# Kernel optimization log

Measured on AMD Instinct MI355X. Metric: run time of the kernel, lower is better.

The kernel has to match this reference:

```python
import jax
import jax.numpy as jnp
from jax import lax
import numpy as np

D_MODEL = 1024
BATCH = 4
SEQ = 8192
DEPTH = 2

MLA_HEADS = 8
MLA_Q_LORA = 384
MLA_KV_LORA = 256
MLA_NOPE_DIM = 64
MLA_ROPE_DIM = 32
MLA_V_DIM = 64
MLA_WIDTH = MLA_HEADS * MLA_V_DIM
ATTN_Q_BLOCK = 128

LRU_WIDTH = 512
LRU_BLOCKS = 8
LRU_BLOCK_DIM = LRU_WIDTH // LRU_BLOCKS
LRU_CONV_WIDTH = 4
LRU_C = 8.0

RET_HEADS = 8
RET_KEY_DIM = 64
RET_VAL_DIM = 64
RET_WIDTH = RET_HEADS * RET_VAL_DIM
RET_CHUNK = 128

N_BRANCHES = 3
BRANCH_WIDTH = 512
ROPE_BASE = 10000.0
LN_EPS = 1e-5
RMS_EPS = 1e-6
DEEPNORM_ALPHA = (2 * DEPTH) ** 0.25
DEEPNORM_BETA = (8 * DEPTH) ** -0.25

IN_SIZES = (MLA_Q_LORA, MLA_KV_LORA, MLA_ROPE_DIM, MLA_WIDTH,
            LRU_WIDTH, LRU_WIDTH,
            RET_HEADS * RET_KEY_DIM, RET_HEADS * RET_KEY_DIM, RET_WIDTH, RET_WIDTH,
            N_BRANCHES * D_MODEL)
IN_COLS = sum(IN_SIZES)
IN_SPLITS = tuple(int(s) for s in np.cumsum(IN_SIZES)[:-1])


def _layer_norm(x, g, b):
    xf = x.astype(jnp.float32)
    mu = jnp.mean(xf, -1, keepdims=True)
    var = jnp.mean(jnp.square(xf - mu), -1, keepdims=True)
    return ((xf - mu) * lax.rsqrt(var + LN_EPS) * g + b).astype(x.dtype)


def _rms_norm(x, g):
    xf = x.astype(jnp.float32)
    return (xf * lax.rsqrt(jnp.mean(jnp.square(xf), -1, keepdims=True) + RMS_EPS) * g).astype(x.dtype)


def _rope(x, pos):
    half = x.shape[-1] // 2
    inv_freq = ROPE_BASE ** (-jnp.arange(half, dtype=jnp.float32) / half)
    ang = pos.astype(jnp.float32)[:, :, None, None] * inv_freq
    cos, sin = jnp.cos(ang), jnp.sin(ang)
    x1 = x[..., :half].astype(jnp.float32)
    x2 = x[..., half:].astype(jnp.float32)
    return jnp.concatenate([x1 * cos - x2 * sin, x2 * cos + x1 * sin], -1).astype(x.dtype)


def _causal_block_attention(q, k, v, scale):
    B, S, H, dq = q.shape
    nb = S // ATTN_Q_BLOCK
    q_blocks = q.reshape(B, nb, ATTN_Q_BLOCK, H, dq).transpose(1, 0, 2, 3, 4)
    starts = jnp.arange(nb, dtype=jnp.int32) * ATTN_Q_BLOCK
    key_idx = jnp.arange(S, dtype=jnp.int32)

    def one_block(args):
        qb, s0 = args
        s = jnp.einsum('bqhd,bkhd->bhqk', qb, k).astype(jnp.float32) * scale
        q_idx = s0 + jnp.arange(ATTN_Q_BLOCK, dtype=jnp.int32)
        mask = key_idx[None, :] <= q_idx[:, None]
        p = jax.nn.softmax(jnp.where(mask, s, -jnp.inf), axis=-1).astype(v.dtype)
        return jnp.einsum('bhqk,bkhd->bqhd', p, v)

    out = lax.map(one_block, (q_blocks, starts))
    return out.transpose(1, 0, 2, 3, 4).reshape(B, S, H, v.shape[-1])


def _mla(q_lat, kv_lat, k_pe, pos, q_norm, w_uq, kv_norm, w_ukv):
    B, S, _ = q_lat.shape
    q = jnp.einsum('bsr,re->bse', _rms_norm(q_lat, q_norm), w_uq)
    q = q.reshape(B, S, MLA_HEADS, MLA_NOPE_DIM + MLA_ROPE_DIM)
    q = jnp.concatenate([q[..., :MLA_NOPE_DIM], _rope(q[..., MLA_NOPE_DIM:], pos)], -1)
    kv = jnp.einsum('bsr,re->bse', _rms_norm(kv_lat, kv_norm), w_ukv)
    kv = kv.reshape(B, S, MLA_HEADS, MLA_NOPE_DIM + MLA_V_DIM)
    k_nope, v = kv[..., :MLA_NOPE_DIM], kv[..., MLA_NOPE_DIM:]
    k_rot = jnp.broadcast_to(_rope(k_pe[:, :, None, :], pos), (B, S, MLA_HEADS, MLA_ROPE_DIM))
    k = jnp.concatenate([k_nope, k_rot], -1)
    o = _causal_block_attention(q, k, v, (MLA_NOPE_DIM + MLA_ROPE_DIM) ** -0.5)
    return o.reshape(B, S, MLA_WIDTH)


def _rglru(u, conv_w, conv_b, w_r, b_r, w_i, b_i, lam):
    B, S, W = u.shape
    xc = lax.conv_general_dilated(u, conv_w[:, None, :], window_strides=(1,),
                                  padding=[(LRU_CONV_WIDTH - 1, 0)],
                                  dimension_numbers=('NWC', 'WIO', 'NWC'),
                                  feature_group_count=W) + conv_b
    xh = xc.reshape(B, S, LRU_BLOCKS, LRU_BLOCK_DIM)
    r = jax.nn.sigmoid(jnp.einsum('bshi,hij->bshj', xh, w_r) + b_r.reshape(LRU_BLOCKS, LRU_BLOCK_DIM)).reshape(B, S, W)
    gi = jax.nn.sigmoid(jnp.einsum('bshi,hij->bshj', xh, w_i) + b_i.reshape(LRU_BLOCKS, LRU_BLOCK_DIM)).reshape(B, S, W)
    log_a = -LRU_C * r.astype(jnp.float32) * jax.nn.softplus(-lam.astype(jnp.float32))
    a = jnp.exp(log_a)
    b = jnp.sqrt(-jnp.expm1(2.0 * log_a)) * (gi * xc).astype(jnp.float32)

    def combine(left, right):
        a1, b1 = left
        a2, b2 = right
        return a1 * a2, a2 * b1 + b2

    _, h = lax.associative_scan(combine, (a, b), axis=1)
    return h.astype(u.dtype)


def _retention(q, k, v, pos, gn_g):
    B, S, _ = q.shape
    H, C = RET_HEADS, RET_CHUNK
    N = S // C
    q = _rope(q.reshape(B, S, H, RET_KEY_DIM), pos)
    k = _rope(k.reshape(B, S, H, RET_KEY_DIM), pos) * (RET_KEY_DIM ** -0.5)
    v = v.reshape(B, S, H, RET_VAL_DIM)
    log_gamma = jnp.log1p(-jnp.exp2(-5.0 - jnp.arange(H, dtype=jnp.float32)))
    idx = jnp.arange(C, dtype=jnp.float32)
    diff = idx[:, None] - idx[None, :]
    decay = jnp.where(diff[None] >= 0, jnp.exp(diff[None] * log_gamma[:, None, None]), 0.0)
    qc = q.reshape(B, N, C, H, RET_KEY_DIM)
    kc = k.reshape(B, N, C, H, RET_KEY_DIM)
    vc = v.reshape(B, N, C, H, RET_VAL_DIM)
    scores = jnp.einsum('bnihd,bnjhd->bnhij', qc, kc) * decay.astype(q.dtype)
    inner = jnp.einsum('bnhij,bnjhe->bnihe', scores, vc)
    k_w = jnp.exp((C - 1.0 - idx)[:, None] * log_gamma[None, :])
    chunk_kv = jnp.einsum('bnjhd,bnjhe->bnhde', kc * k_w[:, :, None].astype(k.dtype), vc).astype(jnp.float32)
    chunk_decay = jnp.exp(C * log_gamma)[None, :, None, None]

    def step(state, kv_n):
        return chunk_decay * state + kv_n, state

    _, prev = lax.scan(step, jnp.zeros((B, H, RET_KEY_DIM, RET_VAL_DIM), jnp.float32),
                       jnp.moveaxis(chunk_kv, 1, 0))
    prev = jnp.moveaxis(prev, 0, 1).astype(q.dtype)
    q_w = jnp.exp((idx + 1.0)[:, None] * log_gamma[None, :])
    cross = jnp.einsum('bnihd,bnhde->bnihe', qc * q_w[:, :, None].astype(q.dtype), prev)
    o = (inner + cross).reshape(B, S, H, RET_VAL_DIM).astype(jnp.float32)
    mu = jnp.mean(o, -1, keepdims=True)
    var = jnp.mean(jnp.square(o - mu), -1, keepdims=True)
    o = (o - mu) * lax.rsqrt(var + LN_EPS) * gn_g.reshape(H, RET_VAL_DIM)
    return o.reshape(B, S, RET_WIDTH).astype(v.dtype)


def setup_inputs(seed: int = 0) -> dict:
    key = jax.random.key(seed)
    ks = jax.random.split(key, 20)
    f32 = jnp.float32

    def nrm(k, shape, scale):
        return jax.random.normal(k, shape, f32) * scale

    x = nrm(ks[0], (BATCH, SEQ, D_MODEL), 1.0)
    positions = (jnp.arange(SEQ, dtype=jnp.int32)[None, :]
                 + jax.random.randint(ks[1], (BATCH, 1), 0, 1024, dtype=jnp.int32))
    w_in = nrm(ks[2], (DEPTH, D_MODEL, IN_COLS), D_MODEL ** -0.5)
    b_merge = nrm(ks[3], (DEPTH, N_BRANCHES * D_MODEL), 0.02)
    mla_q_norm = 1.0 + nrm(ks[4], (DEPTH, MLA_Q_LORA), 0.02)
    mla_w_uq = nrm(ks[5], (DEPTH, MLA_Q_LORA, MLA_HEADS * (MLA_NOPE_DIM + MLA_ROPE_DIM)), MLA_Q_LORA ** -0.5)
    mla_kv_norm = 1.0 + nrm(ks[6], (DEPTH, MLA_KV_LORA), 0.02)
    mla_w_ukv = nrm(ks[7], (DEPTH, MLA_KV_LORA, MLA_HEADS * (MLA_NOPE_DIM + MLA_V_DIM)), MLA_KV_LORA ** -0.5)
    lru_conv_w = nrm(ks[8], (DEPTH, LRU_CONV_WIDTH, LRU_WIDTH), LRU_CONV_WIDTH ** -0.5)
    lru_conv_b = nrm(ks[9], (DEPTH, LRU_WIDTH), 0.02)
    lru_w_r = nrm(ks[10], (DEPTH, LRU_BLOCKS, LRU_BLOCK_DIM, LRU_BLOCK_DIM), LRU_BLOCK_DIM ** -0.5)
    lru_b_r = nrm(ks[11], (DEPTH, LRU_WIDTH), 0.02)
    lru_w_i = nrm(ks[12], (DEPTH, LRU_BLOCKS, LRU_BLOCK_DIM, LRU_BLOCK_DIM), LRU_BLOCK_DIM ** -0.5)
    lru_b_i = nrm(ks[13], (DEPTH, LRU_WIDTH), 0.02)
    a_c = jax.random.uniform(ks[14], (DEPTH, LRU_WIDTH), f32, minval=0.9, maxval=0.999)
    a0 = a_c ** (1.0 / LRU_C)
    lru_lambda = jnp.log(a0) - jnp.log1p(-a0)
    ret_gn_g = 1.0 + nrm(ks[15], (DEPTH, RET_WIDTH), 0.02)
    w_branch = nrm(ks[16], (DEPTH, N_BRANCHES, BRANCH_WIDTH, D_MODEL), BRANCH_WIDTH ** -0.5 * DEEPNORM_BETA)
    w_out = nrm(ks[17], (DEPTH, D_MODEL, D_MODEL), D_MODEL ** -0.5 * DEEPNORM_BETA)
    ln_g = 1.0 + nrm(ks[18], (DEPTH, D_MODEL), 0.02)
    ln_b = nrm(ks[19], (DEPTH, D_MODEL), 0.02)
    return {'x': x, 'positions': positions, 'w_in': w_in, 'b_merge': b_merge,
            'mla_q_norm': mla_q_norm, 'mla_w_uq': mla_w_uq, 'mla_kv_norm': mla_kv_norm, 'mla_w_ukv': mla_w_ukv,
            'lru_conv_w': lru_conv_w, 'lru_conv_b': lru_conv_b, 'lru_w_r': lru_w_r, 'lru_b_r': lru_b_r,
            'lru_w_i': lru_w_i, 'lru_b_i': lru_b_i, 'lru_lambda': lru_lambda, 'ret_gn_g': ret_gn_g,
            'w_branch': w_branch, 'w_out': w_out, 'ln_g': ln_g, 'ln_b': ln_b}


def reference(x, positions, w_in, b_merge, mla_q_norm, mla_w_uq, mla_kv_norm, mla_w_ukv,
              lru_conv_w, lru_conv_b, lru_w_r, lru_b_r, lru_w_i, lru_b_i, lru_lambda, ret_gn_g,
              w_branch, w_out, ln_g, ln_b):
    B, S, _ = x.shape
    for l in range(DEPTH):
        z = jnp.einsum('bsd,de->bse', x, w_in[l])
        (q_lat, kv_lat, k_pe, g_mla, lru_u, g_lru,
         r_q, r_k, r_v, g_ret, merge_logits) = jnp.split(z, IN_SPLITS, axis=-1)
        y_mla = _mla(q_lat, kv_lat, k_pe, positions, mla_q_norm[l], mla_w_uq[l],
                     mla_kv_norm[l], mla_w_ukv[l]) * jax.nn.silu(g_mla)
        y_lru = _rglru(lru_u, lru_conv_w[l], lru_conv_b[l], lru_w_r[l], lru_b_r[l],
                       lru_w_i[l], lru_b_i[l], lru_lambda[l]) * jax.nn.silu(g_lru)
        y_ret = _retention(r_q, r_k, r_v, positions, ret_gn_g[l]) * jax.nn.silu(g_ret)
        gates = jax.nn.sigmoid(merge_logits + b_merge[l]).reshape(B, S, N_BRANCHES, D_MODEL)
        mixed = (gates[:, :, 0] * jnp.einsum('bse,ed->bsd', y_mla, w_branch[l, 0])
                 + gates[:, :, 1] * jnp.einsum('bse,ed->bsd', y_lru, w_branch[l, 1])
                 + gates[:, :, 2] * jnp.einsum('bse,ed->bsd', y_ret, w_branch[l, 2]))
        out = jnp.einsum('bsd,de->bse', mixed, w_out[l])
        x = _layer_norm(DEEPNORM_ALPHA * x + out, ln_g[l], ln_b[l])
    return x
```

## Files before the change

kernel.hip:

```cpp
#include <hip/hip_runtime.h>
#include <hip/hip_cooperative_groups.h>
#include <cstdio>
#include <cstdint>
namespace cg = cooperative_groups;
namespace pg8 {
#define PG8_LAS __attribute__((address_space(3)))
typedef unsigned short bf16_t;
typedef short bf16x8 __attribute__((ext_vector_type(8)));
typedef float f32x4 __attribute__((ext_vector_type(4)));
typedef unsigned u32x4 __attribute__((ext_vector_type(4)));
constexpr int BM = 256, BK = 64, HALF = 128, HTB = HALF * BK * 2  , STAGE_BYTES = 8 * HTB, NXCD = 8, WGM = 8;

__host__ __device__ __forceinline__ int lds_byte(int r, int c) { const int st = (r >> 4) * 2 + (c >> 5), rr = r & 15, cc = c & 31, ob = rr * 64 + cc * 2; return st * 1024 + (ob ^ (((ob >> 9) & 1) << 5)); }
__host__ __device__ __forceinline__ void stage_rc(int b, int& R, int& C) { const int st = b / 1024, sb = b % 1024, swz = sb ^ (((sb >> 9) & 1) << 5); R = (st >> 1) * 16 + swz / 64; C = (st & 1) * 32 + (swz % 64) / 2; }
__host__ __device__ __forceinline__ int perm32(int rho) { const int n = rho >> 4, i = rho & 15; return 8 * (i >> 2) + 4 * n + (i & 3); }

struct Unit { int pm, pn; };
struct Gemm { const bf16_t* A; const bf16_t* Bt; int M, N, K; };

struct StaticOrder {
    int nM, nN, nwg, G, c;
    __host__ __device__ void init(int M, int N, int G_, int c_) { nM = M / BM; nN = N / BM; nwg = nM * nN; G = G_; c = c_; }
    __host__ __device__ bool next(int i, Unit& u) const {
        const long L = (long)i * G + c; if (L >= nwg) return false;
// ... 117 lines not shown
#undef PG8_SA
#undef PG8_SB
#undef PG8_STAGE
#undef PG8_LDA
#undef PG8_LDB
#undef PG8_MMA
#undef PG8_WAIT_V
#undef PG8_WAIT_L
#undef PG8_BAR
#undef PG8_SCHED
}
}
typedef unsigned short bf16_t;
typedef short bf16x8 __attribute__((ext_vector_type(8)));
typedef short s16x4 __attribute__((ext_vector_type(4)));
typedef float f32x4 __attribute__((ext_vector_type(4)));
typedef float f32x2 __attribute__((ext_vector_type(2)));
typedef float f32x16 __attribute__((ext_vector_type(16)));
typedef unsigned u32x4 __attribute__((ext_vector_type(4)));
typedef unsigned u32x2 __attribute__((ext_vector_type(2)));
#define DI __device__ __forceinline__

constexpr int NB = 4, S = 8192, M = NB * S, DEPTH = 2;
constexpr size_t MiB = (size_t)1 << 20;
constexpr size_t W_IN = 0;
constexpr size_t W_G = W_IN + (size_t)4352 * 1024 * 2;
constexpr size_t W_UQ = W_G + (size_t)3072 * 1024 * 2;
constexpr size_t W_UKV = W_UQ + (size_t)768 * 512 * 2;
constexpr size_t W_B = W_UKV + (size_t)1024 * 256 * 2;
constexpr size_t W_O3 = W_B + (size_t)3 * 1024 * 512 * 2;
constexpr size_t W_LRU = W_O3 + (size_t)1024 * 3072 * 2;
constexpr size_t W_LAYER = W_LRU + (size_t)8 * 2 * 64 * 64 * 2;
static_assert(2 * W_LAYER <= 52 * MiB, "weights");
constexpr size_t WS_W = 0;
constexpr size_t WS_SSQ = 52 * MiB;
constexpr size_t WS_SSKV = 53 * MiB;
constexpr size_t WS_LRUS = 54 * MiB;
constexpr size_t WS_LNST = 55 * MiB;
constexpr size_t WS_BAR = 59 * MiB;
constexpr size_t WS_CKV = 60 * MiB;
constexpr size_t WS_XB = 92 * MiB;
constexpr size_t WS_ZQ = 156 * MiB;
constexpr size_t WS_GLRU = 188 * MiB;
constexpr size_t WS_RQ = 220 * MiB;
constexpr size_t WS_ZKV = 252 * MiB;
constexpr size_t WS_GMLA = 268 * MiB;
constexpr size_t WS_LRUU = 300 * MiB;
constexpr size_t WS_RK = 332 * MiB;
constexpr size_t WS_RV = 364 * MiB;
constexpr size_t WS_GRET = 396 * MiB;
constexpr size_t WS_KF = 428 * MiB;
constexpr size_t WS_V = 476 * MiB;
constexpr size_t WS_GP = 252 * MiB;
constexpr size_t WS_MIX = 444 * MiB;
constexpr size_t WS_END = 508 * MiB;
constexpr int LDS_BYTES = 136 * 1024;
#ifndef PHM
#define PHM 0xFFFF
#endif
constexpr float L2_10000 = 13.287712379549449f;
constexpr float C2Q = 0.14724444602590306f;

struct Params { const float* in[20]; float* out; unsigned char* ws; };
typedef const Params __attribute__((address_space(4)))* PP;

DI float bf2f(bf16_t v) { return __uint_as_float(((unsigned)v) << 16); }
DI unsigned pk2(float lo, float hi) { typedef __bf16 b2 __attribute__((ext_vector_type(2))); f32x2 v = {lo, hi}; b2 b = __builtin_convertvector(v, b2); return __builtin_bit_cast(unsigned, b); }
DI bf16_t f2bf(float x) { return (bf16_t)(pk2(x, 0.f) & 0xffffu); }
DI float lo16(unsigned u) { return __uint_as_float(u << 16); }
DI float hi16(unsigned u) { return __uint_as_float(u & 0xffff0000u); }
DI float sigm(float x) { return __builtin_amdgcn_rcpf(1.f + __expf(-x)); }
DI void fsincos(float ang, float& s, float& c) { const float r = __builtin_amdgcn_fractf(ang * 0.15915494309189535f); s = __builtin_amdgcn_sinf(r); c = __builtin_amdgcn_cosf(r); }
DI float ex2(float x) { return __builtin_amdgcn_exp2f(x); }
DI int crow(int r, int hi) { return (r & 3) + 8 * (r >> 2) + 4 * hi; }
#define MFMA32(a, b, c) __builtin_amdgcn_mfma_f32_32x32x16_bf16((a), (b), (c), 0, 0, 0)
#define MFMA16(a, b, c) __builtin_amdgcn_mfma_f32_16x16x32_bf16((a), (b), (c), 0, 0, 0)
#define LDS_FENCE() asm volatile("s_waitcnt lgkmcnt(0)" ::: "memory")
typedef short v4i16_t __attribute__((ext_vector_type(4)));
DI s16x4 trrd(const void* p) { return __builtin_bit_cast(s16x4, __builtin_amdgcn_ds_read_tr16_b64_v4i16((__attribute__((address_space(3))) v4i16_t*)p)); }
DI bf16x8 cat8(s16x4 lo, s16x4 hi) { return __builtin_shufflevector(lo, hi, 0, 1, 2, 3, 4, 5, 6, 7); }
DI bf16x8 pack8(float a0, float a1, float a2, float a3, float a4, float a5, float a6, float a7) { u32x4 w = {pk2(a0, a1), pk2(a2, a3), pk2(a4, a5), pk2(a6, a7)}; return __builtin_bit_cast(bf16x8, w); }

DI void cvt_job(const float* __restrict__ W, int ldw, int sc0, int k0, int kvalid, bf16_t* WT, int ldd, int drow0, int dk0, const float* kscale, float* scr, int lane) {
#pragma unroll
    for (int i = 0; i < 32; ++i) { const int kk = 2 * i + (lane >> 5), k = k0 + kk; float v = 0.f;
        if (sc0 >= 0 && k < kvalid) { v = W[(size_t)k * ldw + sc0 + (lane & 31)]; if (kscale) v *= kscale[k]; }
        scr[kk * 33 + (lane & 31)] = v; }
    LDS_FENCE();
    const int c = lane & 7;
#pragma unroll
    for (int j = 0; j < 4; ++j) { const int n = (lane >> 3) + 8 * j; const float* s = scr + (8 * c) * 33 + n;
        u32x4 o; o.x = pk2(s[0 * 33], s[1 * 33]); o.y = pk2(s[2 * 33], s[3 * 33]); o.z = pk2(s[4 * 33], s[5 * 33]); o.w = pk2(s[6 * 33], s[7 * 33]);
        *(u32x4*)(WT + (size_t)(drow0 + n) * ldd + dk0 + 8 * c) = o; }
    LDS_FENCE();
}
DI void cvt_rows_bf16(const float* __restrict__ src, bf16_t* dst, int gtid, int nthr) {
    const size_t n8 = (size_t)M * 1024 / 8;
    for (size_t i = gtid; i < n8; i += nthr) { const f32x4 a = ((const f32x4*)src)[2 * i], b = ((const f32x4*)src)[2 * i + 1];
        u32x4 o = {pk2(a.x, a.y), pk2(a.z, a.w), pk2(b.x, b.y), pk2(b.z, b.w)}; ((u32x4*)dst)[i] = o; }
}
DI void phase0(PP p, unsigned char* smem, int tid, int lane, int wave, int blk, int G) {
    float* scr = (float*)(smem + wave * 8448);
    const int gw = blk * 8 + wave, NGW = G * 8;
    constexpr int J1 = 136 * 16, J2 = 96 * 16, J3 = 24 * 8, J4 = 32 * 4, J5 = 3 * 32 * 8, J6 = 32 * 16, J7 = 32, JL = J1 + J2 + J3 + J4 + J5 + J6 + J7;
    for (int it = gw; it < DEPTH * JL; it += NGW) {
        const int l = it / JL; int r = it % JL;
        unsigned char* wl = p->ws + WS_W + (size_t)l * W_LAYER;
        const float* win = p->in[2] + (size_t)l * 1024 * 7328;
        if (r < J1) { const int g = r >> 4, kt = r & 15; int sc; if (g < 12) sc = 32 * g; else if (g == 12) sc = 640; else if (g < 16) sc = -1; else if (g < 24) sc = 384 + 32 * (g - 16); else sc = 672 + 32 * (g - 24);
            cvt_job(win, 7328, sc, 64 * kt, 1024, (bf16_t*)(wl + W_IN), 1024, 32 * g, 64 * kt, nullptr, scr, lane); continue; }
        r -= J1;
        if (r < J2) { const int g = r >> 4, kt = r & 15; cvt_job(win, 7328, 4256 + 32 * g, 64 * kt, 1024, (bf16_t*)(wl + W_G), 1024, 32 * g, 64 * kt, nullptr, scr, lane); continue; }
        r -= J2;
        if (r < J3) { const int g = r >> 3, kt = r & 7; cvt_job(p->in[5] + (size_t)l * 384 * 768, 768, 32 * g, 64 * kt, 384, (bf16_t*)(wl + W_UQ), 512, 32 * g, 64 * kt, p->in[4] + l * 384, scr, lane); continue; }
        r -= J3;
        if (r < J4) { const int g = r >> 2, kt = r & 3; const int gg = g & 15, h = gg >> 1, d0 = (gg & 1) * 32; const int sc = h * 128 + d0 + (g >= 16 ? 64 : 0);
            cvt_job(p->in[7] + (size_t)l * 256 * 1024, 1024, sc, 64 * kt, 256, (bf16_t*)(wl + W_UKV), 256, 32 * g, 64 * kt, p->in[6] + l * 256, scr, lane); continue; }
        r -= J4;
        if (r < J5) { const int br = r / 256, rr = r % 256, g = rr >> 3, kt = rr & 7;
            cvt_job(p->in[16] + (size_t)(l * 3 + br) * 512 * 1024, 1024, 32 * g, 64 * kt, 512, (bf16_t*)(wl + W_B) + (size_t)br * 1024 * 512, 512, 32 * g, 64 * kt, nullptr, scr, lane); continue; }
        r -= J5;
        if (r < J6) { const int g = r >> 4, kt = r & 15;
            cvt_job(p->in[17] + (size_t)l * 1024 * 1024, 1024, 32 * g, 64 * kt, 1024, (bf16_t*)(wl + W_O3), 1024, 32 * g, 64 * kt, nullptr, scr, lane); continue; }
        r -= J6;
        { const int h = r >> 2, gate = (r >> 1) & 1, grp = r & 1; const float* src = (gate ? p->in[12] : p->in[10]) + (size_t)(l * 8 + h) * 4096;
            cvt_job(src, 64, 32 * grp, 0, 64, (bf16_t*)(wl + W_LRU), 64, (h * 2 + gate) * 64 + 32 * grp, 0, nullptr, scr, lane); }
    }
    cvt_rows_bf16(p->in[0], (bf16_t*)(p->ws + WS_XB), blk * 512 + tid, G * 512);
}

typedef const pg8::f32x4 (&AccRef)[2][2][4][2];
struct EpiZ {
    static constexpr bool PERM = true, AFTER_DRAIN = false;
    unsigned char* ws;
    DI void operator()(AccRef acc, const pg8::Unit& u, int wr, int wc, int fr, int fq) const {
        asm volatile("" : "+v"(fr), "+v"(fq));
        const int pn = u.pn; size_t boff; int pitch, coff;
        if (pn < 2) { boff = WS_ZQ; pitch = 512; coff = 256 * pn; }
        else if (pn == 2) { boff = WS_ZKV; pitch = 256; coff = 0; }
        else { const int s = (pn - 3) >> 1; coff = 256 * ((pn - 3) & 1); pitch = 512;
            boff = s == 0 ? WS_GMLA : s == 1 ? WS_LRUU : s == 2 ? WS_GLRU : s == 3 ? WS_RQ : s == 4 ? WS_RK : s == 5 ? WS_RV : WS_GRET; }
        bf16_t* base = (bf16_t*)(ws + boff);
        float* ssq = (float*)(ws + WS_SSQ); float* sskv = (float*)(ws + WS_SSKV);
        const int row0 = u.pm * 256 + wr * 64 + fr, col0 = coff + wc * 32 + 8 * fq;
#pragma unroll
        for (int ai = 0; ai < 2; ++ai)
#pragma unroll
            for (int m = 0; m < 4; ++m) { const int row = row0 + ai * 128 + m * 16; bf16_t* rowp = base + (size_t)row * pitch + col0; float ss = 0.f;
#pragma unroll
                for (int bj = 0; bj < 2; ++bj) { const pg8::f32x4 v0 = acc[ai][bj][m][0], v1 = acc[ai][bj][m][1];
                    u32x4 w = {pk2(v0[0], v0[1]), pk2(v0[2], v0[3]), pk2(v1[0], v1[1]), pk2(v1[2], v1[3])}; *(u32x4*)(rowp + bj * 128) = w;
                    if (pn != 1 || bj == 0) ss += (v0[0] * v0[0] + v0[1] * v0[1]) + (v0[2] * v0[2] + v0[3] * v0[3]) + (v1[0] * v1[0] + v1[1] * v1[1]) + (v1[2] * v1[2] + v1[3] * v1[3]); }
                if (pn <= 2) { ss += __shfl_xor(ss, 16); ss += __shfl_xor(ss, 32);
                    if (fq == 0) { if (pn < 2) ssq[(size_t)row * 8 + pn * 4 + wc] = ss; else sskv[(size_t)row * 4 + wc] = ss; } } }
    }
};
struct EpiQ {
    static constexpr bool PERM = false, AFTER_DRAIN = false;
    const float* ssq; const int* pos; bf16_t* Q;
    DI void operator()(AccRef acc, const pg8::Unit& u, int wr, int wc, int fr, int fq) const {
        asm volatile("" : "+v"(fr), "+v"(fq));
        float invf[4];
#pragma unroll
        for (int e = 0; e < 4; ++e) invf[e] = ex2(-(float)(4 * fq + e) * (L2_10000 / 16.f));
        const int g0 = (u.pn * 256 + wc * 32) >> 5; const bool rope0 = (g0 % 3) == 2, rope1 = ((g0 + 4) % 3) == 2;
        const int row0 = u.pm * 256 + wr * 64 + fr, col0 = u.pn * 256 + wc * 32 + 4 * fq;
#pragma unroll
        for (int ai = 0; ai < 2; ++ai)
#pragma unroll
            for (int m = 0; m < 4; ++m) { const int row = row0 + ai * 128 + m * 16;
                const f32x4 s0 = *(const f32x4*)(ssq + (size_t)row * 8), s1 = *(const f32x4*)(ssq + (size_t)row * 8 + 4);
                const float ss = ((s0.x + s0.y) + (s0.z + s0.w)) + ((s1.x + s1.y) + (s1.z + s1.w));
                const float rs = rsqrtf(ss * (1.f / 384.f) + 1e-6f) * C2Q;
                float cs[4] = {1.f, 1.f, 1.f, 1.f}, sn[4] = {0.f, 0.f, 0.f, 0.f};
                if (rope0 || rope1) { const float pf = (float)pos[row];
#pragma unroll
                    for (int e = 0; e < 4; ++e) fsincos(pf * invf[e], sn[e], cs[e]); }
#pragma unroll
                for (int bj = 0; bj < 2; ++bj) { pg8::f32x4 v0 = acc[ai][bj][m][0] * rs, v1 = acc[ai][bj][m][1] * rs;
                    if (bj ? rope1 : rope0) {
#pragma unroll
                        for (int e = 0; e < 4; ++e) { const float x1 = v0[e], x2 = v1[e]; v0[e] = x1 * cs[e] - x2 * sn[e]; v1[e] = x2 * cs[e] + x1 * sn[e]; } }
                    bf16_t* dst = Q + (size_t)row * 768 + col0 + bj * 128;
                    u32x2 w0 = {pk2(v0[0], v0[1]), pk2(v0[2], v0[3])}, w1 = {pk2(v1[0], v1[1]), pk2(v1[2], v1[3])};
                    *(u32x2*)dst = w0; *(u32x2*)(dst + 16) = w1; } }
    }
};
struct EpiKV {
    static constexpr bool PERM = true, AFTER_DRAIN = false;
    const float* sskv; bf16_t* KF; bf16_t* V;
    DI void operator()(AccRef acc, const pg8::Unit& u, int wr, int wc, int fr, int fq) const {
        asm volatile("" : "+v"(fr), "+v"(fq));
        const int row0 = u.pm * 256 + wr * 64 + fr;
        const bool isk = u.pn < 2; bf16_t* base = isk ? KF : V; const int pitch = isk ? 768 : 512;
        const int c0 = u.pn * 256 + wc * 32 + 8 * fq, c1 = c0 + 128;
        const int o0 = isk ? (c0 >> 6) * 96 + (c0 & 63) : c0 - 512, o1 = isk ? (c1 >> 6) * 96 + (c1 & 63) : c1 - 512;
#pragma unroll
        for (int ai = 0; ai < 2; ++ai)
#pragma unroll
            for (int m = 0; m < 4; ++m) { const int row = row0 + ai * 128 + m * 16;
                const f32x4 s0 = *(const f32x4*)(sskv + (size_t)row * 4);
                const float rs = rsqrtf(((s0.x + s0.y) + (s0.z + s0.w)) * (1.f / 256.f) + 1e-6f);
                bf16_t* rowp = base + (size_t)row * pitch;
#pragma unroll
                for (int bj = 0; bj < 2; ++bj) { const pg8::f32x4 v0 = acc[ai][bj][m][0] * rs, v1 = acc[ai][bj][m][1] * rs;
                    u32x4 w = {pk2(v0[0], v0[1]), pk2(v0[2], v0[3]), pk2(v1[0], v1[1]), pk2(v1[2], v1[3])};
                    *(u32x4*)(rowp + (bj ? o1 : o0)) = w; } }
    }
};
struct EpiGate {
    static constexpr bool PERM = true, AFTER_DRAIN = false;
    const float* bias; bf16_t* GP;
    DI void operator()(AccRef acc, const pg8::Unit& u, int wr, int wc, int fr, int fq) const {
        asm volatile("" : "+v"(fr), "+v"(fq));
        const int row0 = u.pm * 256 + wr * 64 + fr, col0 = u.pn * 256 + wc * 32 + 8 * fq;
        f32x4 bv[2][2];
#pragma unroll
        for (int bj = 0; bj < 2; ++bj)
#pragma unroll
            for (int n = 0; n < 2; ++n) bv[bj][n] = *(const f32x4*)(bias + col0 + bj * 128 + 4 * n);
#pragma unroll
        for (int ai = 0; ai < 2; ++ai)
#pragma unroll
            for (int m = 0; m < 4; ++m) { const int row = row0 + ai * 128 + m * 16;
#pragma unroll
                for (int bj = 0; bj < 2; ++bj) { pg8::f32x4 v0 = acc[ai][bj][m][0] + bv[bj][0], v1 = acc[ai][bj][m][1] + bv[bj][1];
#pragma unroll
                    for (int e = 0; e < 4; ++e) { v0[e] = sigm(v0[e]); v1[e] = sigm(v1[e]); }
                    u32x4 w = {pk2(v0[0], v0[1]), pk2(v0[2], v0[3]), pk2(v1[0], v1[1]), pk2(v1[2], v1[3])};
                    *(u32x4*)(GP + (size_t)row * 3072 + col0 + bj * 128) = w; } }
    }
};
struct EpiP {
    static constexpr bool PERM = true, AFTER_DRAIN = false;
    const bf16_t* GP; bf16_t* MIX;
    DI void operator()(AccRef acc, const pg8::Unit& u, int wr, int wc, int fr, int fq) const {
        asm volatile("" : "+v"(fr), "+v"(fq));
        const int br = u.pn >> 2;
        const int row0 = (u.pm & 127) * 256 + wr * 64 + fr, col0 = (u.pn & 3) * 256 + wc * 32 + 8 * fq;
#pragma unroll
        for (int ai = 0; ai < 2; ++ai)
#pragma unroll
            for (int m = 0; m < 4; ++m) { const int row = row0 + ai * 128 + m * 16;
#pragma unroll
                for (int bj = 0; bj < 2; ++bj) { const pg8::f32x4 v0 = acc[ai][bj][m][0], v1 = acc[ai][bj][m][1];
                    const u32x4 g = *(const u32x4*)(GP + (size_t)row * 3072 + br * 1024 + col0 + bj * 128);
                    float o[8] = {v0[0] * lo16(g.x), v0[1] * hi16(g.x), v0[2] * lo16(g.y), v0[3] * hi16(g.y), v1[0] * lo16(g.z), v1[1] * hi16(g.z), v1[2] * lo16(g.w), v1[3] * hi16(g.w)};
                    u32x4* mp = (u32x4*)(MIX + (size_t)row * 1024 + col0 + bj * 128);
                    if (br != 0) { const u32x4 mv = *mp; o[0] += lo16(mv.x); o[1] += hi16(mv.x); o[2] += lo16(mv.y); o[3] += hi16(mv.y); o[4] += lo16(mv.z); o[5] += hi16(mv.z); o[6] += lo16(mv.w); o[7] += hi16(mv.w); }
                    u32x4 w = {pk2(o[0], o[1]), pk2(o[2], o[3]), pk2(o[4], o[5]), pk2(o[6], o[7])};
                    *mp = w; } }
    }
};
struct BrOrder {
    pg8::StaticOrder so;
    __device__ bool next(int i, pg8::Unit& u) const { const int j = i / 3, br = i - 3 * j; if (!so.next(j, u)) return false; u.pm += 128 * br; u.pn += 4 * br; return true; }
    DI void a_ready(const pg8::Unit&) const {}
    DI void done(const pg8::Unit&) const {}
};
struct EpiOut {
    static constexpr bool PERM = false, AFTER_DRAIN = false;
    const float* xin; float* out; float* lnst;
    DI void operator()(AccRef acc, const pg8::Unit& u, int wr, int wc, int fr, int fq) const {
        asm volatile("" : "+v"(fr), "+v"(fq));
        const int row0 = u.pm * 256 + wr * 64 + fr, col0 = u.pn * 256 + wc * 32 + 4 * fq;
#pragma unroll
        for (int ai = 0; ai < 2; ++ai)
#pragma unroll
            for (int m = 0; m < 4; ++m) { const int row = row0 + ai * 128 + m * 16; float s1 = 0.f, s2 = 0.f;
#pragma unroll
                for (int bj = 0; bj < 2; ++bj)
#pragma unroll
                    for (int n = 0; n < 2; ++n) { const size_t o = (size_t)row * 1024 + col0 + bj * 128 + n * 16;
                        const f32x4 xv = *(const f32x4*)(xin + o); f32x4 t;
#pragma unroll
                        for (int e = 0; e < 4; ++e) { t[e] = 1.4142135623730951f * xv[e] + acc[ai][bj][m][n][e]; s1 += t[e]; s2 += t[e] * t[e]; }
                        *(f32x4*)(out + o) = t; }
                s1 += __shfl_xor(s1, 16); s1 += __shfl_xor(s1, 32); s2 += __shfl_xor(s2, 16); s2 += __shfl_xor(s2, 32);
                if (fq == 0) { f32x2 v = {s1, s2}; *(f32x2*)(lnst + ((size_t)row * 16 + u.pn * 4 + wc) * 2) = v; } }
    }
};

DI void krot_phase(PP p, int gtid, int nthr) {
    const bf16_t* zq = (const bf16_t*)(p->ws + WS_ZQ); bf16_t* KF = (bf16_t*)(p->ws + WS_KF); const int* pos = (const int*)p->in[1];
    for (int idx = gtid; idx < M * 16; idx += nthr) { const int row = idx >> 4, j = idx & 15;
        const float x1 = bf2f(zq[(size_t)row * 512 + 384 + j]), x2 = bf2f(zq[(size_t)row * 512 + 400 + j]);
        float s_, c_; fsincos((float)pos[row] * ex2(-(float)j * (L2_10000 / 16.f)), s_, c_);
        const bf16_t o1 = f2bf(x1 * c_ - x2 * s_), o2 = f2bf(x2 * c_ + x1 * s_);
        bf16_t* d = KF + (size_t)row * 768 + 64 + j;
#pragma unroll
        for (int h = 0; h < 8; ++h) { d[h * 96] = o1; d[h * 96 + 16] = o2; } }
}

template <bool PASS2> DI void lru_pass(PP p, int l, unsigned char* smem, int tid, int lane, int wave, int blk, int G) {
    bf16_t* u_img = (bf16_t*)smem;
    bf16_t* xc_img = (bf16_t*)(smem + 19456);
    float* a_img = (float*)(smem + 19456 + 16640);
    float* b_img = a_img + 16 * 512;
    const bf16_t* U = (const bf16_t*)(p->ws + WS_LRUU); bf16_t* GY = (bf16_t*)(p->ws + WS_GLRU);
    const bf16_t* LW = (const bf16_t*)(p->ws + WS_W + (size_t)l * W_LAYER + W_LRU);
    float* SUM = (float*)(p->ws + WS_LRUS);
    const int c = tid;
    const float* cw = p->in[8] + (size_t)l * 4 * 512;
    const float cw0 = cw[c], cw1 = cw[512 + c], cw2 = cw[1024 + c], cw3 = cw[1536 + c], cb = p->in[9][l * 512 + c];
    float brv[4], biv[4], spv[4];
#pragma unroll
    for (int nt = 0; nt < 4; ++nt) { const int ch = 64 * wave + 16 * nt + (lane & 15); brv[nt] = p->in[11][l * 512 + ch]; biv[nt] = p->in[13][l * 512 + ch]; spv[nt] = 8.f * log1pf(expf(-p->in[14][l * 512 + ch])); }
    bf16x8 wrf[4][2], wif[4][2];
#pragma unroll
    for (int nt = 0; nt < 4; ++nt) {
        const bf16_t* wr_ = LW + (size_t)((wave * 2 + 0) * 64 + 16 * nt + (lane & 15)) * 64 + 8 * (lane >> 4);
        const bf16_t* wi_ = LW + (size_t)((wave * 2 + 1) * 64 + 16 * nt + (lane & 15)) * 64 + 8 * (lane >> 4);
        wrf[nt][0] = *(const bf16x8*)wr_; wrf[nt][1] = *(const bf16x8*)(wr_ + 32); wif[nt][0] = *(const bf16x8*)wi_; wif[nt][1] = *(const bf16x8*)(wi_ + 32); }
    for (int sc = blk; sc < 256; sc += G) {
        const int b = sc >> 6, n = sc & 63; const size_t row0 = (size_t)b * S + n * 128;
        float h = 0.f, Ap = 1.f;
        if (PASS2) {
            const float* sp = SUM + ((size_t)(b * 64) * 512 + c) * 2;
            for (int m0 = 0; m0 < n; m0 += 8) { f32x2 ab[8];
#pragma unroll
                for (int i = 0; i < 8; ++i) { f32x2 v = {1.f, 0.f}; if (m0 + i < n) v = *(const f32x2*)(sp + (size_t)(m0 + i) * 1024); ab[i] = v; }
#pragma unroll
                for (int i = 0; i < 8; ++i) h = ab[i].x * h + ab[i].y; } }
        u32x4 ureg[3];
#define LRU_ULOAD(T0) do { _Pragma("unroll") for (int k_ = 0; k_ < 3; ++k_) { const int i_ = tid + 512 * k_; const int r_ = i_ >> 6, cc_ = i_ & 63; const long grow_ = (long)(T0) - 3 + r_; u32x4 v_ = {0u, 0u, 0u, 0u}; \
            if (i_ < 19 * 64 && grow_ >= (long)b * S) v_ = *(const u32x4*)(U + (size_t)grow_ * 512 + cc_ * 8); ureg[k_] = v_; } } while (0)
        LRU_ULOAD(row0);
        for (int sub = 0; sub < 8; ++sub) {
            const size_t t0 = row0 + sub * 16;
#pragma unroll
            for (int k_ = 0; k_ < 3; ++k_) { const int i_ = tid + 512 * k_; if (i_ < 19 * 64) *(u32x4*)(u_img + (i_ >> 6) * 512 + (i_ & 63) * 8) = ureg[k_]; }
            __syncthreads();
            if (sub < 7) LRU_ULOAD(t0 + 16);
#pragma unroll
            for (int t = 0; t < 16; ++t) { const float xc = cb + cw0 * bf2f(u_img[t * 512 + c]) + cw1 * bf2f(u_img[(t + 1) * 512 + c]) + cw2 * bf2f(u_img[(t + 2) * 512 + c]) + cw3 * bf2f(u_img[(t + 3) * 512 + c]);
                xc_img[t * 520 + c] = f2bf(xc); }
            __syncthreads();
            {
                const bf16_t* ap = xc_img + (lane & 15) * 520 + 64 * wave + 8 * (lane >> 4);
                const bf16x8 a0 = *(const bf16x8*)ap, a1 = *(const bf16x8*)(ap + 32);
#pragma unroll
                for (int nt = 0; nt < 4; ++nt) {
                    f32x4 ar = {0.f, 0.f, 0.f, 0.f}, ai = {0.f, 0.f, 0.f, 0.f};
                    ar = MFMA16(a0, wrf[nt][0], ar); ar = MFMA16(a1, wrf[nt][1], ar);
                    ai = MFMA16(a0, wif[nt][0], ai); ai = MFMA16(a1, wif[nt][1], ai);
                    const int ch = 64 * wave + 16 * nt + (lane & 15);
#pragma unroll
                    for (int j = 0; j < 4; ++j) { const int tok = 4 * (lane >> 4) + j;
                        const float r = sigm(ar[j] + brv[nt]), gi = sigm(ai[j] + biv[nt]);
                        const float la = -r * spv[nt]; const float a = __expf(la); const float x2 = 2.f * la;
                        const float em = x2 < -0.5f ? 1.f - __expf(x2) : -x2 * (1.f + x2 * (0.5f + x2 * ((1.f / 6.f) + x2 * ((1.f / 24.f) + x2 * (1.f / 120.f)))));
                        const float mult = __builtin_amdgcn_sqrtf(em);
                        const float xcv = bf2f(xc_img[tok * 520 + ch]);
                        a_img[tok * 512 + ch] = a; b_img[tok * 512 + ch] = mult * gi * xcv; }
                }
            }
            __syncthreads();
#pragma unroll
            for (int t = 0; t < 16; ++t) { const float a = a_img[t * 512 + c], bb = b_img[t * 512 + c]; h = a * h + bb;
                if (!PASS2) Ap *= a;
                else { const size_t o = (t0 + t) * 512 + c; const float g = bf2f(GY[o]); GY[o] = f2bf(h * g * sigm(g)); } }
        }
        if (!PASS2) { f32x2 v = {Ap, h}; *(f32x2*)(SUM + ((size_t)sc * 512 + c) * 2) = v; }
        __syncthreads();
    }
}

DI void unpack8(u32x4 v, float (&f)[8]) { f[0] = lo16(v.x); f[1] = hi16(v.x); f[2] = lo16(v.y); f[3] = hi16(v.y); f[4] = lo16(v.z); f[5] = hi16(v.z); f[6] = lo16(v.w); f[7] = hi16(v.w); }
DI u32x4 packv8(const float (&f)[8]) { u32x4 w = {pk2(f[0], f[1]), pk2(f[2], f[3]), pk2(f[4], f[5]), pk2(f[6], f[7])}; return w; }
DI void ret_pass1(PP p, unsigned char* smem, int lane, int wave, int blk, int G) {
    bf16_t* Kimg = (bf16_t*)(smem + wave * 12288); bf16_t* Vimg = Kimg + 32 * 96;
    bf16_t* RQ = (bf16_t*)(p->ws + WS_RQ); bf16_t* RK = (bf16_t*)(p->ws + WS_RK); const bf16_t* RV = (const bf16_t*)(p->ws + WS_RV);
    float* CKV = (float*)(p->ws + WS_CKV); const int* pos = (const int*)p->in[1];
    const int r32 = lane & 31, hi = lane >> 5, q4 = (lane & 15) >> 2, pp = lane & 3, blk16 = (lane >> 4) & 1;
    for (int u = blk * 8 + wave; u < 2048; u += G * 8) {
        const int h = u & 7, n = (u >> 3) & 63, b = u >> 9;
        const float l2g = log2f(1.f - exp2f(-5.f - (float)h));
        const size_t rowbase = (size_t)b * S + n * 128;
        f32x16 acc[2][2];
#pragma unroll
        for (int i = 0; i < 2; ++i)
#pragma unroll
            for (int j = 0; j < 2; ++j)
#pragma unroll
                for (int r = 0; r < 16; ++r) acc[i][j][r] = 0.f;
        for (int st = 0; st < 4; ++st) {
#pragma unroll
            for (int it = 0; it < 2; ++it) {
                const int item = it * 64 + lane, tl = item >> 2, g = item & 3, d0 = 8 * g; const int tok = 32 * st + tl;
                const size_t row = rowbase + tok, off = row * 512 + 64 * h + d0;
                float q1[8], q2[8], k1[8], k2[8];
                unpack8(*(const u32x4*)(RQ + off), q1); unpack8(*(const u32x4*)(RQ + off + 32), q2);
                unpack8(*(const u32x4*)(RK + off), k1); unpack8(*(const u32x4*)(RK + off + 32), k2);
                const u32x4 v1 = *(const u32x4*)(RV + off), v2 = *(const u32x4*)(RV + off + 32);
                const float pf = (float)pos[row]; const float kw = ex2((float)(127 - tok) * l2g);
                float kw1[8], kw2[8];
#pragma unroll
                for (int jj = 0; jj < 8; ++jj) { float s_, c_; fsincos(pf * ex2(-(float)(d0 + jj) * (L2_10000 / 32.f)), s_, c_);
                    const float a = q1[jj], bq = q2[jj]; q1[jj] = a * c_ - bq * s_; q2[jj] = bq * c_ + a * s_;
                    const float ck = k1[jj], dk = k2[jj]; k1[jj] = (ck * c_ - dk * s_) * 0.125f; k2[jj] = (dk * c_ + ck * s_) * 0.125f;
                    kw1[jj] = k1[jj] * kw; kw2[jj] = k2[jj] * kw; }
                *(u32x4*)(RQ + off) = packv8(q1); *(u32x4*)(RQ + off + 32) = packv8(q2);
                *(u32x4*)(RK + off) = packv8(k1); *(u32x4*)(RK + off + 32) = packv8(k2);
                *(u32x4*)(Kimg + tl * 96 + d0) = packv8(kw1); *(u32x4*)(Kimg + tl * 96 + d0 + 32) = packv8(kw2);
                *(u32x4*)(Vimg + tl * 96 + d0) = v1; *(u32x4*)(Vimg + tl * 96 + d0 + 32) = v2;
            }
// ... 294 lines not shown

__device__ __forceinline__ XcdBarrier xcd_barrier_post(unsigned* bar, volatile XLAS unsigned* st) {
    XcdBarrier b; b.bar = bar; b.x = xb_xcc_id(); b.st = st;
    if (threadIdx.x == 0) (void)xb_add(&bar[XB_XCNT(b.x)], 1u);
    return b;
}
__device__ __forceinline__ void xcd_barrier_complete(unsigned* bar, unsigned x, unsigned& nloc, unsigned& nx) {
    const unsigned G = gridDim.x * gridDim.y * gridDim.z;
    unsigned sum, cnt, mine, sp = 0u;
    for (;;) {
        sum = 0u; cnt = 0u; mine = 0u;
#pragma unroll
        for (unsigned j = 0; j < 16; ++j) { const unsigned c = xb_ld(&bar[XB_XCNT(j)]); sum += c; cnt += (c > 0u) ? 1u : 0u; mine = (j == x) ? c : mine; }
        if (sum == G) break;
        __builtin_amdgcn_s_sleep(1);
        if ((++sp & 255u) == 0u) { if (xb_ld(&bar[XB_TMO])) break; if (sp > XB_SPIN_CAP) { atomicAdd(&bar[XB_TMO], 1u); break; } }
    }
    nloc = mine > 0u ? mine : 1u; nx = cnt > 0u ? cnt : 1u;
}

__device__ __forceinline__ void xcd_barrier(const XcdBarrier& b) {
    asm volatile("s_waitcnt vmcnt(0)" ::: "memory");
    __syncthreads();
    if (threadIdx.x == 0) {
        unsigned* bar = b.bar;
        __builtin_amdgcn_s_waitcnt(0);
        unsigned nloc = b.st[0], nx = b.st[1];
        if (nloc == 0u) { xcd_barrier_complete(bar, b.x, nloc, nx); b.st[0] = nloc; b.st[1] = nx; }
        const unsigned old = xb_add(&bar[XB_XSUB(b.x)], 1u);
        const unsigned gen = old / nloc;
        if (old + 1u == (gen + 1u) * nloc) {
            __builtin_amdgcn_fence(__ATOMIC_RELEASE, "agent");
            asm volatile("s_waitcnt vmcnt(0)" ::: "memory");
            const unsigned og = xb_add(&bar[XB_TOP], 1u);
            const unsigned tg = og / nx;
            if (og + 1u == (tg + 1u) * nx) xb_add(&bar[XB_TOPGEN], 1u);
            else XB_SPIN(xb_ld(&bar[XB_TOPGEN]) == tg, bar);
            __builtin_amdgcn_fence(__ATOMIC_ACQUIRE, "agent");
            xb_add(&bar[XB_XGEN(b.x)], 1u);
            asm volatile("s_waitcnt vmcnt(0)" ::: "memory");
        } else {
            XB_SPIN(xb_ld(&bar[XB_XGEN(b.x)]) == gen, bar);
            __builtin_amdgcn_fence(__ATOMIC_ACQUIRE, "agent");
            asm volatile("s_waitcnt vmcnt(0)" ::: "memory");
        }
    }
    __syncthreads();
}


#define PH() do { asm volatile("" : "+v"(tid)); asm volatile("" : "+s"(q)); ws = q->ws; lane = tid & 63; wave = __builtin_amdgcn_readfirstlane(tid >> 6); } while (0)
template <int l> DI void run_layer(unsigned char* smem, const XcdBarrier& xbar) {
    int tid = threadIdx.x, lane = tid & 63, wave = __builtin_amdgcn_readfirstlane(tid >> 6);
    const int G = gridDim.x, blk = blockIdx.x;
    PG8_LAS unsigned char* glds = (PG8_LAS unsigned char*)smem;
    PP q = (PP)__builtin_amdgcn_kernarg_segment_ptr();
    unsigned char* ws = q->ws;
        const unsigned char* wl = ws + WS_W + (size_t)l * W_LAYER;
        const float* xcur = (l == 0) ? q->in[0] : q->out;
        PH(); if (PHM & 2) { pg8::Gemm g{(const bf16_t*)(ws + WS_XB), (const bf16_t*)(wl + W_IN), M, 4352, 1024}; pg8::StaticOrder so; so.init(M, 4352, G, blk);
          EpiZ E{ws}; pg8::gemm_phase<EpiZ, pg8::StaticOrder, true, true>(glds, g, so, E); }
        xcd_barrier(xbar);
        PH(); if (PHM & 4) { pg8::Gemm g{(const bf16_t*)(ws + WS_ZQ), (const bf16_t*)(wl + W_UQ), M, 768, 512}; pg8::StaticOrder so; so.init(M, 768, G, blk);
          EpiQ E{(const float*)(ws + WS_SSQ), (const int*)q->in[1], (bf16_t*)(ws + WS_XB)}; pg8::gemm_phase<EpiQ, pg8::StaticOrder, true, true>(glds, g, so, E); }
        PH(); if (PHM & 8) { pg8::Gemm g{(const bf16_t*)(ws + WS_ZKV), (const bf16_t*)(wl + W_UKV), M, 1024, 256}; pg8::StaticOrder so; so.init(M, 1024, G, blk);
          EpiKV E{(const float*)(ws + WS_SSKV), (bf16_t*)(ws + WS_KF), (bf16_t*)(ws + WS_V)}; pg8::gemm_phase<EpiKV, pg8::StaticOrder, true, true>(glds, g, so, E); }
        __syncthreads();
        PH(); if (PHM & 16) krot_phase(q, blk * 512 + tid, G * 512);
        PH(); if (PHM & 32) lru_pass<false>(q, l, smem, tid, lane, wave, blk, G);
        __syncthreads();
        PH(); if (PHM & 64) ret_pass1(q, smem, lane, wave, blk, G);
        xcd_barrier(xbar);
        PH(); if (PHM & 128) ret_prefix(q, blk * 512 + tid, G * 512);
        PH(); if (PHM & 256) lru_pass<true>(q, l, smem, tid, lane, wave, blk, G);
        __syncthreads();
        PH(); if (PHM & 512) attn_phase(q, smem, tid, lane, wave, blk, G);
        xcd_barrier(xbar);
        PH(); if (PHM & 1024) ret_pass2(q, l, smem, lane, wave, blk, G);
        cvt_rows_bf16(xcur, (bf16_t*)(ws + WS_XB), blk * 512 + tid, G * 512);
        xcd_barrier(xbar);
        PH(); if (PHM & 2048) { pg8::Gemm g{(const bf16_t*)(ws + WS_XB), (const bf16_t*)(wl + W_G), M, 3072, 1024}; pg8::StaticOrder so; so.init(M, 3072, G, blk);
          EpiGate E{q->in[3] + l * 3072, (bf16_t*)(ws + WS_GP)}; pg8::gemm_phase<EpiGate, pg8::StaticOrder, true, true>(glds, g, so, E); }
        xcd_barrier(xbar);
        PH(); if (PHM & 4096) {
            pg8::Gemm g{(const bf16_t*)(ws + WS_ZQ), (const bf16_t*)(wl + W_B), 3 * M, 3072, 512}; BrOrder so; so.so.init(M, 1024, G, blk);
            EpiP E{(const bf16_t*)(ws + WS_GP), (bf16_t*)(ws + WS_MIX)}; pg8::gemm_phase<EpiP, BrOrder, true, true>(glds, g, so, E);
        }
        xcd_barrier(xbar);
        PH(); if (PHM & 8192) { pg8::Gemm g{(const bf16_t*)(ws + WS_MIX), (const bf16_t*)(wl + W_O3), M, 1024, 1024}; pg8::StaticOrder so; so.init(M, 1024, G, blk);
          EpiOut E{xcur, q->out, (float*)(ws + WS_LNST)}; pg8::gemm_phase<EpiOut, pg8::StaticOrder, true, true>(glds, g, so, E); }
        xcd_barrier(xbar);
        PH(); if (PHM & 16384) ln_phase(q, l, l + 1 < DEPTH, lane, wave, blk, G);
        if (l + 1 < DEPTH) xcd_barrier(xbar);
}

__global__ void __launch_bounds__(512, 2) mega_fwd(Params p) {
    extern __shared__ __attribute__((aligned(16))) unsigned char smem[];
    cg::grid_group grid = cg::this_grid();
    volatile XLAS unsigned* xst = (volatile XLAS unsigned*)(smem + LDS_BYTES - 16);
    if (threadIdx.x < 4) xst[threadIdx.x] = 0u;
    __syncthreads();
    const XcdBarrier xbar = xcd_barrier_post((unsigned*)(((PP)__builtin_amdgcn_kernarg_segment_ptr())->ws + WS_BAR), xst);
    {
        int tid = threadIdx.x, lane = tid & 63, wave = __builtin_amdgcn_readfirstlane(tid >> 6);
        const int G = gridDim.x, blk = blockIdx.x;
        PP q = (PP)__builtin_amdgcn_kernarg_segment_ptr();
        unsigned char* ws = q->ws;
        PH(); if (PHM & 1) phase0(q, smem, tid, lane, wave, blk, G);
        grid.sync();
    }
    run_layer<0>(smem, xbar);
    run_layer<1>(smem, xbar);
}

extern "C" void kernel_launch(void* const* d_in, const int* in_sizes, int n_in, void* d_out, int out_size, void* d_ws, size_t ws_size, hipStream_t stream) {
    static int grid_blocks = 0;
    if (grid_blocks == 0) {
        if (n_in != 20 || out_size != M * 1024 || ws_size < WS_END) { fprintf(stderr, "kernel_launch: unexpected shapes (n_in %d out %d ws %zu)\n", n_in, out_size, ws_size); grid_blocks = -1; return; }
        int dev = 0, cus = 0, per_cu = 0;
        hipGetDevice(&dev); hipDeviceGetAttribute(&cus, hipDeviceAttributeMultiprocessorCount, dev);
        if (hipFuncSetAttribute((const void*)mega_fwd, hipFuncAttributeMaxDynamicSharedMemorySize, LDS_BYTES) != hipSuccess) { fprintf(stderr, "kernel_launch: hipFuncSetAttribute failed\n"); }
        if (hipOccupancyMaxActiveBlocksPerMultiprocessor(&per_cu, (const void*)mega_fwd, 512, LDS_BYTES) != hipSuccess || per_cu < 1) { fprintf(stderr, "kernel_launch: occupancy query says %d\n", per_cu); per_cu = 1; }
        (void)hipGetLastError();
        grid_blocks = cus;
    }
    if (grid_blocks < 0) return;
    if (hipMemsetAsync((char*)d_ws + WS_BAR, 0, XCD_BAR_WORDS * sizeof(unsigned), stream) != hipSuccess) { fprintf(stderr, "kernel_launch: hipMemsetAsync failed\n"); return; }
    Params p{};
    for (int i = 0; i < 20; ++i) p.in[i] = (const float*)d_in[i];
    p.out = (float*)d_out; p.ws = (unsigned char*)d_ws;
    void* args[] = {&p};
    hipError_t e = hipLaunchCooperativeKernel((const void*)mega_fwd, dim3(grid_blocks), dim3(512), args, LDS_BYTES, stream);
    if (e != hipSuccess) fprintf(stderr, "cooperative launch failed: %s (grid %d)\n", hipGetErrorString(e), grid_blocks);
}
```

Measured before the change: 3.325 ms.

## Split branch GEMM per branch, zero barriers in-kernel, simplify LRU prefix loop

The fused three-branch projection GEMM with its custom BrOrder schedule is replaced by three sequential per-branch GEMM phases using the static order. The EpiP epilogue now takes the branch index as a field instead of decoding it from the tile coordinates. The host-side memset of the barrier words is dropped, and block 0 now zeroes them inside the kernel before grid.sync. The LRU pass-2 prefix recurrence loses its batched 8-wide loads, and the weight-conversion unroll is capped at 8. These changes mostly simplify the code; they may cost GEMM tile balance and load-level parallelism while saving one host-side memset launch.

```diff
diff --git a/kernel.hip b/kernel.hip
--- a/kernel.hip
+++ b/kernel.hip
@@ -223,7 +223,7 @@
 DI bf16x8 pack8(float a0, float a1, float a2, float a3, float a4, float a5, float a6, float a7) { u32x4 w = {pk2(a0, a1), pk2(a2, a3), pk2(a4, a5), pk2(a6, a7)}; return __builtin_bit_cast(bf16x8, w); }
 
 DI void cvt_job(const float* __restrict__ W, int ldw, int sc0, int k0, int kvalid, bf16_t* WT, int ldd, int drow0, int dk0, const float* kscale, float* scr, int lane) {
-#pragma unroll
+#pragma unroll 8
     for (int i = 0; i < 32; ++i) { const int kk = 2 * i + (lane >> 5), k = k0 + kk; float v = 0.f;
         if (sc0 >= 0 && k < kvalid) { v = W[(size_t)k * ldw + sc0 + (lane & 31)]; if (kscale) v *= kscale[k]; }
         scr[kk * 33 + (lane & 31)] = v; }
@@ -374,11 +374,10 @@
 };
 struct EpiP {
     static constexpr bool PERM = true, AFTER_DRAIN = false;
-    const bf16_t* GP; bf16_t* MIX;
+    const bf16_t* GP; bf16_t* MIX; int br;
     DI void operator()(AccRef acc, const pg8::Unit& u, int wr, int wc, int fr, int fq) const {
         asm volatile("" : "+v"(fr), "+v"(fq));
-        const int br = u.pn >> 2;
-        const int row0 = (u.pm & 127) * 256 + wr * 64 + fr, col0 = (u.pn & 3) * 256 + wc * 32 + 8 * fq;
+        const int row0 = u.pm * 256 + wr * 64 + fr, col0 = u.pn * 256 + wc * 32 + 8 * fq;
 #pragma unroll
         for (int ai = 0; ai < 2; ++ai)
 #pragma unroll
@@ -392,12 +391,6 @@
                     u32x4 w = {pk2(o[0], o[1]), pk2(o[2], o[3]), pk2(o[4], o[5]), pk2(o[6], o[7])};
                     *mp = w; } }
     }
-};
-struct BrOrder {
-    pg8::StaticOrder so;
-    __device__ bool next(int i, pg8::Unit& u) const { const int j = i / 3, br = i - 3 * j; if (!so.next(j, u)) return false; u.pm += 128 * br; u.pn += 4 * br; return true; }
-    DI void a_ready(const pg8::Unit&) const {}
-    DI void done(const pg8::Unit&) const {}
 };
 struct EpiOut {
     static constexpr bool PERM = false, AFTER_DRAIN = false;
@@ -456,13 +449,7 @@
     for (int sc = blk; sc < 256; sc += G) {
         const int b = sc >> 6, n = sc & 63; const size_t row0 = (size_t)b * S + n * 128;
         float h = 0.f, Ap = 1.f;
-        if (PASS2) {
-            const float* sp = SUM + ((size_t)(b * 64) * 512 + c) * 2;
-            for (int m0 = 0; m0 < n; m0 += 8) { f32x2 ab[8];
-#pragma unroll
-                for (int i = 0; i < 8; ++i) { f32x2 v = {1.f, 0.f}; if (m0 + i < n) v = *(const f32x2*)(sp + (size_t)(m0 + i) * 1024); ab[i] = v; }
-#pragma unroll
-                for (int i = 0; i < 8; ++i) h = ab[i].x * h + ab[i].y; } }
+        if (PASS2) { for (int m = 0; m < n; ++m) { const f32x2 ab = *(const f32x2*)(SUM + ((size_t)(b * 64 + m) * 512 + c) * 2); h = ab.x * h + ab.y; } }
         u32x4 ureg[3];
 #define LRU_ULOAD(T0) do { _Pragma("unroll") for (int k_ = 0; k_ < 3; ++k_) { const int i_ = tid + 512 * k_; const int r_ = i_ >> 6, cc_ = i_ & 63; const long grow_ = (long)(T0) - 3 + r_; u32x4 v_ = {0u, 0u, 0u, 0u}; \
             if (i_ < 19 * 64 && grow_ >= (long)b * S) v_ = *(const u32x4*)(U + (size_t)grow_ * 512 + cc_ * 8); ureg[k_] = v_; } } while (0)
@@ -923,9 +910,10 @@
         PH(); if (PHM & 2048) { pg8::Gemm g{(const bf16_t*)(ws + WS_XB), (const bf16_t*)(wl + W_G), M, 3072, 1024}; pg8::StaticOrder so; so.init(M, 3072, G, blk);
           EpiGate E{q->in[3] + l * 3072, (bf16_t*)(ws + WS_GP)}; pg8::gemm_phase<EpiGate, pg8::StaticOrder, true, true>(glds, g, so, E); }
         xcd_barrier(xbar);
-        PH(); if (PHM & 4096) {
-            pg8::Gemm g{(const bf16_t*)(ws + WS_ZQ), (const bf16_t*)(wl + W_B), 3 * M, 3072, 512}; BrOrder so; so.so.init(M, 1024, G, blk);
-            EpiP E{(const bf16_t*)(ws + WS_GP), (bf16_t*)(ws + WS_MIX)}; pg8::gemm_phase<EpiP, BrOrder, true, true>(glds, g, so, E);
+        PH(); if (PHM & 4096) for (int br = 0; br < 3; ++br) {
+            const size_t yoff = br == 0 ? WS_ZQ : br == 1 ? WS_GLRU : WS_RQ;
+            pg8::Gemm g{(const bf16_t*)(ws + yoff), (const bf16_t*)(wl + W_B) + (size_t)br * 1024 * 512, M, 1024, 512}; pg8::StaticOrder so; so.init(M, 1024, G, blk);
+            EpiP E{(const bf16_t*)(ws + WS_GP), (bf16_t*)(ws + WS_MIX), br}; pg8::gemm_phase<EpiP, pg8::StaticOrder, true, true>(glds, g, so, E);
         }
         xcd_barrier(xbar);
         PH(); if (PHM & 8192) { pg8::Gemm g{(const bf16_t*)(ws + WS_MIX), (const bf16_t*)(wl + W_O3), M, 1024, 1024}; pg8::StaticOrder so; so.init(M, 1024, G, blk);
@@ -941,7 +929,7 @@
     volatile XLAS unsigned* xst = (volatile XLAS unsigned*)(smem + LDS_BYTES - 16);
     if (threadIdx.x < 4) xst[threadIdx.x] = 0u;
     __syncthreads();
-    const XcdBarrier xbar = xcd_barrier_post((unsigned*)(((PP)__builtin_amdgcn_kernarg_segment_ptr())->ws + WS_BAR), xst);
+    if (blockIdx.x == 0) { unsigned* bw = (unsigned*)(((PP)__builtin_amdgcn_kernarg_segment_ptr())->ws + WS_BAR); for (int i = threadIdx.x; i < XCD_BAR_WORDS; i += 512) bw[i] = 0u; }
     {
         int tid = threadIdx.x, lane = tid & 63, wave = __builtin_amdgcn_readfirstlane(tid >> 6);
         const int G = gridDim.x, blk = blockIdx.x;
@@ -950,6 +938,7 @@
         PH(); if (PHM & 1) phase0(q, smem, tid, lane, wave, blk, G);
         grid.sync();
     }
+    const XcdBarrier xbar = xcd_barrier_post((unsigned*)(((PP)__builtin_amdgcn_kernarg_segment_ptr())->ws + WS_BAR), xst);
     run_layer<0>(smem, xbar);
     run_layer<1>(smem, xbar);
 }
@@ -966,7 +955,6 @@
         grid_blocks = cus;
     }
     if (grid_blocks < 0) return;
-    if (hipMemsetAsync((char*)d_ws + WS_BAR, 0, XCD_BAR_WORDS * sizeof(unsigned), stream) != hipSuccess) { fprintf(stderr, "kernel_launch: hipMemsetAsync failed\n"); return; }
     Params p{};
     for (int i = 0; i < 20; ++i) p.in[i] = (const float*)d_in[i];
     p.out = (float*)d_out; p.ws = (unsigned char*)d_ws;
```

Measured after the change: 3.281 ms. About the same (-1.3%).
